# Optimization experiments

Measured on AMD Instinct MI355X. Metric: run time of the kernel, lower is better.

Reference implementation:

```python
import math
import jax, jax.numpy as jnp
from jax import lax
import numpy as np

D_MODEL = 2048
BATCH = 4
SEQ = 4096
DEPTH = 4

GRID_W = 64
CTX_LEN = 256
EPS = 1e-6
CONV_K = 3
CHUNK = 128
N_BRANCH = 4
BRANCH_WIDTH = D_MODEL // 2
SSD_INNER = BRANCH_WIDTH
SSD_HEAD_DIM = 64
SSD_HEADS = SSD_INNER // SSD_HEAD_DIM
SSD_GROUPS = 4
SSD_STATE = 128
SSD_CONV_CH = SSD_INNER + 2 * SSD_GROUPS * SSD_STATE
POOL_WIDTH = BRANCH_WIDTH
POOL_WINDOWS = (2, 4, 8, 16)
N_POOL = len(POOL_WINDOWS)
POOL_GROUP = POOL_WIDTH // N_POOL
SC_WIDTH = BRANCH_WIDTH
RET_V = BRANCH_WIDTH
RET_HEADS = 8
RET_V_HEAD = RET_V // RET_HEADS
RET_K_HEAD = RET_V_HEAD // 2
RET_QK = RET_HEADS * RET_K_HEAD
ROPE_BASE = 10000.0
D_FF = 256 * ((8 * D_MODEL // 3 + 255) // 256)
SPLIT_SIZES = (SSD_INNER, SSD_CONV_CH, SSD_HEADS, POOL_WIDTH, SC_WIDTH, SC_WIDTH, SC_WIDTH,
               RET_QK, RET_QK, RET_V, RET_V)
IN_COLS = sum(SPLIT_SIZES)
SPLIT_OFFSETS = tuple(int(o) for o in np.cumsum(SPLIT_SIZES)[:-1])


def rmsnorm(x, w):
    xf = x.astype(jnp.float32)
    y = xf * lax.rsqrt(jnp.mean(jnp.square(xf), axis=-1, keepdims=True) + EPS)
    return (y * w).astype(x.dtype)


def head_layernorm(y):
    yf = y.astype(jnp.float32)
    mu = jnp.mean(yf, axis=-1, keepdims=True)
    var = jnp.mean(jnp.square(yf - mu), axis=-1, keepdims=True)
    return ((yf - mu) * lax.rsqrt(var + EPS)).astype(y.dtype)


def modulate(h, shift, scale):
    return h * (1.0 + scale) + shift


def dwconv_centered(u, w):
    k_taps = w.shape[0]
    pad = k_taps // 2
    n = u.shape[1]
    up = jnp.pad(u, ((0, 0), (pad, pad), (0, 0)))
    y = up[:, 0:n] * w[0]
    for j in range(1, k_taps):
        y = y + up[:, j:j + n] * w[j]
    return y


def chunked_scan(q, k, v, log_a, h0):
    bsz, n, nh, dn = q.shape
    dp = v.shape[-1]
    nc = n // CHUNK
    f32 = jnp.float32
    qc = q.astype(f32).reshape(bsz, nc, CHUNK, nh, dn)
    kc = k.astype(f32).reshape(bsz, nc, CHUNK, nh, dn)
    vc = v.astype(f32).reshape(bsz, nc, CHUNK, nh, dp)
    cum = jnp.cumsum(log_a.astype(f32).reshape(bsz, nc, CHUNK, nh), axis=2)
    causal = jnp.tril(jnp.ones((CHUNK, CHUNK), dtype=bool))[None, None, :, :, None]
    seg = cum[:, :, :, None, :] - cum[:, :, None, :, :]
    decay = jnp.exp(jnp.where(causal, seg, -jnp.inf))
    scores = jnp.einsum('bcihn,bcjhn->bcijh', qc, kc) * decay
    y_intra = jnp.einsum('bcijh,bcjhp->bcihp', scores, vc)
    last = cum[:, :, -1:, :]
    w_in = jnp.exp(last - cum)
    states = jnp.einsum('bcjhn,bcjhp->bchnp', kc * w_in[..., None], vc)
    chunk_decay = jnp.exp(last[:, :, 0, :])

    def step(h, inp):
        s, d = inp
        return h * d[:, :, None, None] + s, h

    h_final, h_enter = lax.scan(step, h0.astype(f32),
                                (jnp.moveaxis(states, 1, 0), jnp.moveaxis(chunk_decay, 1, 0)))
    h_enter = jnp.moveaxis(h_enter, 0, 1)
    y_inter = jnp.einsum('bcihn,bchnp->bcihp', qc, h_enter) * jnp.exp(cum)[..., None]
    y = (y_intra + y_inter).reshape(bsz, n, nh, dp)
    return y.astype(q.dtype), h_final


def bidir_scan(q, k, v_f, v_b, la_f, la_b, h0_f, h0_b):
    y_f, h_f = chunked_scan(q, k, v_f, la_f, h0_f)
    fl = lambda a: jnp.flip(a, axis=1)
    y_b, h_b = chunked_scan(fl(q), fl(k), fl(v_b), fl(la_b), h0_b)
    return y_f + fl(y_b), h_f, h_b


def axial_rope(t, rows):
    dh = t.shape[-1]
    half = dh // 2
    quarter = half // 2
    f32 = jnp.float32
    row = jnp.repeat(jnp.arange(rows), GRID_W).astype(f32)
    col = jnp.tile(jnp.arange(GRID_W), rows).astype(f32)
    inv = ROPE_BASE ** (-jnp.arange(quarter, dtype=f32) / quarter)

    def rot(xp, pos):
        ang = pos[:, None] * inv[None, :]
        cos = jnp.cos(ang)[None, :, None, :]
        sin = jnp.sin(ang)[None, :, None, :]
        x1 = xp[..., :quarter].astype(f32)
        x2 = xp[..., quarter:].astype(f32)
        return jnp.concatenate([x1 * cos - x2 * sin, x1 * sin + x2 * cos], axis=-1)

    return jnp.concatenate([rot(t[..., :half], row), rot(t[..., half:], col)], axis=-1).astype(t.dtype)


def multiscale_pool(u, pool_w, pool_scale):
    bsz, n, _ = u.shape
    f32 = jnp.float32
    g = u.reshape(bsz, n, N_POOL, POOL_GROUP).astype(f32)
    cs = jnp.pad(jnp.cumsum(g, axis=1), ((0, 0), (1, 0), (0, 0), (0, 0)))
    t = jnp.arange(n)
    means = []
    for gi, win in enumerate(POOL_WINDOWS):
        lo = jnp.clip(t - win // 2, 0, n)
        hi = jnp.clip(t - win // 2 + win, 0, n)
        csg = cs[:, :, gi]
        s = csg[:, hi] - csg[:, lo]
        means.append(s / (hi - lo).astype(f32)[None, :, None])
    pooled = (jnp.stack(means, axis=2) - g).astype(u.dtype)
    y = jnp.einsum('blgc,gcd->blgd', pooled, pool_w)
    return y.reshape(bsz, n, POOL_WIDTH) * pool_scale


def stream_features(h, lp, rows):
    bsz, n, _ = h.shape
    f32 = jnp.float32
    u = h @ lp['w_in']
    z, xbc, dt_raw, pool_in, sc_b, sc_c, sc_x, rq, rk, rv, rg = jnp.split(u, SPLIT_OFFSETS, axis=-1)
    xbc = jax.nn.silu(dwconv_centered(xbc, lp['ssd_conv_w']) + lp['ssd_conv_b'])
    xs, bm, cm = jnp.split(xbc, (SSD_INNER, SSD_INNER + SSD_GROUPS * SSD_STATE), axis=-1)
    xh = xs.reshape(bsz, n, SSD_HEADS, SSD_HEAD_DIM)
    rep = SSD_HEADS // SSD_GROUPS
    bm = jnp.repeat(bm.reshape(bsz, n, SSD_GROUPS, SSD_STATE), rep, axis=2)
    cm = jnp.repeat(cm.reshape(bsz, n, SSD_GROUPS, SSD_STATE), rep, axis=2)
    dt = jax.nn.softplus(dt_raw.astype(f32)[:, :, None, :] + lp['ssd_dt_bias'].astype(f32))
    a = -jnp.exp(lp['ssd_a_log'].astype(f32))
    la = dt * a
    v = xh[:, :, None] * dt[..., None]
    ssd = (cm, bm, v[:, :, 0], v[:, :, 1], la[:, :, 0], la[:, :, 1])
    q = rq.reshape(bsz, n, RET_HEADS, RET_K_HEAD) * (RET_K_HEAD ** -0.5)
    k = rk.reshape(bsz, n, RET_HEADS, RET_K_HEAD)
    if rows is not None:
        q = axial_rope(q, rows)
        k = axial_rope(k, rows)
    vr = rv.reshape(bsz, n, RET_HEADS, RET_V_HEAD)
    la_r = jnp.broadcast_to(jax.nn.log_sigmoid(lp['ret_decay_logit'].astype(f32)), (bsz, n, 2, RET_HEADS))
    ret = (q, k, vr, vr, la_r[:, :, 0], la_r[:, :, 1])
    return dict(ssd=ssd, ret=ret, xh=xh, z=z, pool_in=pool_in, sc=(sc_b, sc_c, sc_x), rg=rg)


def mixer_out(h, f, y_ssd_scan, y_ret_scan, lp):
    bsz, n, _ = h.shape
    y = (y_ssd_scan + f['xh'] * lp['ssd_d'][:, None]).reshape(bsz, n, SSD_INNER)
    y_ssd = rmsnorm(y * jax.nn.silu(f['z']), lp['ssd_norm_w'])
    y_pool = multiscale_pool(f['pool_in'], lp['pool_w'], lp['pool_scale'])
    sc_b, sc_c, sc_x = f['sc']
    y_sc = sc_b * dwconv_centered(sc_c * sc_x, lp['sconv_w'])
    y_ret = jax.nn.silu(f['rg']) * head_layernorm(y_ret_scan).reshape(bsz, n, RET_V)
    merged = None
    for i, yb in enumerate((y_ssd, y_pool, y_sc, y_ret)):
        gate = jax.nn.sigmoid(h @ lp['w_gate'][i] + lp['b_gate'][i])
        term = gate * (yb @ lp['w_branch'][i])
        merged = term if merged is None else merged + term
    return merged @ lp['w_o']


def conv_ffn(h, lp):
    u = dwconv_centered(h @ lp['ffn_up'], lp['ffn_conv_w']) + lp['ffn_conv_b']
    a, b = jnp.split(u, 2, axis=-1)
    return (jax.nn.silu(a) * b) @ lp['ffn_down']


def setup_inputs(seed: int = 0) -> dict:
    key = jax.random.key(seed)
    k = jax.random.split(key, 28)
    f32 = jnp.float32
    L, D = DEPTH, D_MODEL

    def nrm(kk, shape, scale):
        return jax.random.normal(kk, shape, f32) * scale

    def gain(kk, shape):
        return 1.0 + nrm(kk, shape, 0.02)

    dt0 = jnp.exp(jax.random.uniform(k[11], (L, 2, SSD_HEADS), f32, math.log(1e-3), math.log(1e-1)))
    gam = 1.0 - jnp.exp2(-(5.0 + jnp.arange(RET_HEADS, dtype=f32)))
    gam_logit = jnp.log(gam) - jnp.log1p(-gam)
    return {
        'x': nrm(k[0], (BATCH, SEQ, D), 1.0),
        'c': nrm(k[1], (BATCH, D), 1.0),
        'ctx': nrm(k[2], (BATCH, CTX_LEN, D), 1.0),
        'c_ctx': nrm(k[3], (D,), 1.0),
        'w_mod': nrm(k[4], (L, D, 6 * D), 0.5 * D ** -0.5),
        'b_mod': nrm(k[5], (L, 6 * D), 0.01),
        'norm1_w': gain(k[6], (L, D)),
        'w_in': nrm(k[7], (L, D, IN_COLS), D ** -0.5),
        'ssd_conv_w': nrm(k[8], (L, CONV_K, SSD_CONV_CH), CONV_K ** -0.5),
        'ssd_conv_b': nrm(k[9], (L, SSD_CONV_CH), 0.01),
        'ssd_a_log': jnp.log(jax.random.uniform(k[10], (L, 2, SSD_HEADS), f32, 1.0, 16.0)),
        'ssd_dt_bias': dt0 + jnp.log(-jnp.expm1(-dt0)),
        'ssd_d': 1.0 + nrm(k[12], (L, SSD_HEADS), 0.1),
        'ssd_norm_w': gain(k[13], (L, SSD_INNER)),
        'pool_w': nrm(k[14], (L, N_POOL, POOL_GROUP, POOL_GROUP), POOL_GROUP ** -0.5),
        'pool_scale': gain(k[15], (L, POOL_WIDTH)),
        'sconv_w': nrm(k[16], (L, CONV_K, SC_WIDTH), CONV_K ** -0.5),
        'ret_decay_logit': jnp.broadcast_to(gam_logit, (L, 2, RET_HEADS)) + nrm(k[17], (L, 2, RET_HEADS), 0.05),
        'w_branch': nrm(k[18], (L, N_BRANCH, BRANCH_WIDTH, D), BRANCH_WIDTH ** -0.5),
        'w_gate': nrm(k[19], (L, N_BRANCH, D, D), D ** -0.5),
        'b_gate': nrm(k[20], (L, N_BRANCH, D), 0.01),
        'w_o': nrm(k[21], (L, D, D), D ** -0.5),
        'norm2_w': gain(k[22], (L, D)),
        'ffn_up': nrm(k[23], (L, D, 2 * D_FF), D ** -0.5),
        'ffn_conv_w': nrm(k[24], (L, CONV_K, 2 * D_FF), CONV_K ** -0.5),
        'ffn_conv_b': nrm(k[25], (L, 2 * D_FF), 0.01),
        'ffn_down': nrm(k[26], (L, D_FF, D), D_FF ** -0.5),
        'final_norm_w': gain(k[27], (D,)),
    }


def reference(x, c, ctx, c_ctx, w_mod, b_mod, norm1_w, w_in, ssd_conv_w, ssd_conv_b, ssd_a_log,
              ssd_dt_bias, ssd_d, ssd_norm_w, pool_w, pool_scale, sconv_w, ret_decay_logit,
              w_branch, w_gate, b_gate, w_o, norm2_w, ffn_up, ffn_conv_w, ffn_conv_b, ffn_down,
              final_norm_w):
    bsz, n_lat, _ = x.shape
    rows = n_lat // GRID_W
    xl, xc = x, ctx
    ssd0 = jnp.zeros((bsz, SSD_HEADS, SSD_STATE, SSD_HEAD_DIM), jnp.float32)
    ret0 = jnp.zeros((bsz, RET_HEADS, RET_K_HEAD, RET_V_HEAD), jnp.float32)
# ... rest of the reference not shown
```

## Files before the change

### kernel.hip

```cpp
#include <hip/hip_runtime.h>
#include <cstdio>
#include <cstdint>

#ifndef MK_PER_PHASE
#define MK_PER_PHASE 0
#endif

namespace pg8 {
#define PG8_LAS __attribute__((address_space(3)))
typedef unsigned short bf16_t;
typedef short bf16x8 __attribute__((ext_vector_type(8)));
typedef float f32x4 __attribute__((ext_vector_type(4)));
typedef unsigned u32x4 __attribute__((ext_vector_type(4)));
constexpr int BM = 256, BK = 64, HALF = 128, HTB = HALF * BK * 2, STAGE_BYTES = 8 * HTB, NXCD = 8, WGM = 8;

__host__ __device__ __forceinline__ int lds_byte(int r, int c) { const int st = (r >> 4) * 2 + (c >> 5), rr = r & 15, cc = c & 31, ob = rr * 64 + cc * 2; return st * 1024 + (ob ^ (((ob >> 9) & 1) << 5)); }
__host__ __device__ __forceinline__ void stage_rc(int b, int& R, int& C) { const int st = b / 1024, sb = b % 1024, swz = sb ^ (((sb >> 9) & 1) << 5); R = (st >> 1) * 16 + swz / 64; C = (st & 1) * 32 + (swz % 64) / 2; }
__host__ __device__ __forceinline__ int perm32(int rho) { const int n = rho >> 4, i = rho & 15; return 8 * (i >> 2) + 4 * n + (i & 3); }

struct Unit { int pm, pn, sub; };
struct Gemm { const char* A; const char* B; size_t a_tile, a_pn, a_sub, b_tile, b_sub; int lda, ldb, K; };

template <int NSUB> struct TileOrder {
    int nM, nN, nwg, G, c, wgm;
    __device__ __forceinline__ void init(int nM_, int nN_, int G_, int c_, int wgm_ = 4) { nM = nM_; nN = nN_; nwg = nM * nN; G = G_; c = c_; wgm = wgm_; }
    __device__ __forceinline__ bool next(int i, Unit& u) const {
        const int sub = i % NSUB; const long L = (long)(i / NSUB) * G + c; if (L >= nwg) return false;
        int wgid = (int)L; { const int q = nwg / NXCD, r = nwg % NXCD, xcd = wgid % NXCD, off = wgid / NXCD; wgid = (xcd < r ? xcd * (q + 1) : r * (q + 1) + (xcd - r) * q) + off; }
        const int nig = wgm * nN, gid = wgid / nig, fm = gid * wgm, gsz = (nM - fm) < wgm ? (nM - fm) : wgm;
        u.pm = fm + ((wgid % nig) % gsz); u.pn = (wgid % nig) / gsz; u.sub = sub; return true;
    }
};

template <int NSUB> struct SplitOrder {
    int nM, nN, pm0, G, c;
    __device__ __forceinline__ void init(int nM_, int nN_, int pm0_, int G_, int c_) { nM = nM_; nN = nN_; pm0 = pm0_; G = G_; c = c_; }
    __device__ __forceinline__ bool next(int i, Unit& u) const {
        const int j = i * G + c; if (j >= nM * nN * NSUB) return false;
        const int tile = j / NSUB; u.sub = j % NSUB; u.pm = pm0 + tile / nN; u.pn = tile % nN; return true;
    }
};
typedef __bf16 bf16x2_t __attribute__((ext_vector_type(2)));
typedef float f32x2_t __attribute__((ext_vector_type(2)));
__device__ __forceinline__ unsigned cvt_pk_bf16(float lo, float hi) { const f32x2_t v = {lo, hi}; return __builtin_bit_cast(unsigned, __builtin_convertvector(v, bf16x2_t)); }

template <class Epi, class Sched>
__device__ __forceinline__ void gemm_phase(PG8_LAS unsigned char* lds, const Gemm g, const Sched& S, const Epi& E) {
    int tid_ = threadIdx.x; asm volatile("" : "+v"(tid_));
    const int tid = tid_, wid = __builtin_amdgcn_readfirstlane(tid >> 6), lane = tid & 63, wr = wid >> 2, wc = wid & 3, fr = lane & 15, fq = lane >> 4;
    const int K = g.K, nt = K / BK;
    unsigned voffA[2], voffB[2];
#pragma unroll
    for (int i = 0; i < 2; ++i) { int R, C; stage_rc(tid * 16 + i * 8192, R, C); const int Rb = Epi::PERM ? ((R & ~31) + perm32(R & 31)) : R;
        voffA[i] = (unsigned)(R * g.lda + C) * 2u; voffB[i] = (unsigned)(Rb * g.ldb + C) * 2u; }
    const size_t kstep = (size_t)(BK * 2);
    const size_t hstepA = (size_t)HALF * g.lda * 2, hstepB = (size_t)HALF * g.ldb * 2;
    const unsigned ldsw = (unsigned)wid * 1024u;
    const int aoff = lds_byte(wr * 64 + fr, fq * 8), boff = lds_byte(wc * 32 + fr, fq * 8);
#define PG8_SA(b, h) (((b) * 2 + (h)) * HTB)
#define PG8_SB(b, h) ((4 + (b) * 2 + (h)) * HTB)
#define PG8_STAGE(bufoff, gbase, voff) do { _Pragma("unroll") for (int _i = 0; _i < 2; ++_i) \
        __builtin_amdgcn_global_load_lds((const unsigned*)((const char*)(gbase) + (voff)[_i]), (PG8_LAS unsigned*)(lds + (bufoff) + ldsw + _i * 8192), 16, 0, 0); } while (0)
#define PG8_LDA(dst, b, h) do { _Pragma("unroll") for (int m = 0; m < 4; ++m) _Pragma("unroll") for (int k = 0; k < 2; ++k) dst[m][k] = *(const PG8_LAS bf16x8*)(lds + PG8_SA(b, h) + aoff + m * 2048 + k * 1024); } while (0)
#define PG8_LDB(dst, b, h) do { _Pragma("unroll") for (int n = 0; n < 2; ++n) _Pragma("unroll") for (int k = 0; k < 2; ++k) dst[n][k] = *(const PG8_LAS bf16x8*)(lds + PG8_SB(b, h) + boff + n * 2048 + k * 1024); } while (0)
#define PG8_MMA(ai, bj, At, Bt) do { __builtin_amdgcn_s_setprio(1); _Pragma("unroll") for (int m = 0; m < 4; ++m) _Pragma("unroll") for (int n = 0; n < 2; ++n) _Pragma("unroll") for (int k = 0; k < 2; ++k) \
        acc[ai][bj][m][n] = __builtin_amdgcn_mfma_f32_16x16x32_bf16(Bt[n][k], At[m][k], acc[ai][bj][m][n], 0, 0, 0); __builtin_amdgcn_s_setprio(0); } while (0)
#define PG8_WAIT_V(n) asm volatile("s_waitcnt vmcnt(" #n ")" ::: "memory")
#define PG8_WAIT_L(n) asm volatile("s_waitcnt lgkmcnt(" #n ")" ::: "memory")
#define PG8_BAR __builtin_amdgcn_s_barrier()
#define PG8_SCHED __builtin_amdgcn_sched_barrier(0)
    Unit cur, nxt; int ui = 0;
    if (!S.next(0, cur)) return;
    if constexpr (Epi::PRE) E.pre(lds, cur, wid, lane, 0);
    f32x4 acc[2][2][4][2];
#pragma unroll
    for (int a = 0; a < 2; ++a)
#pragma unroll
        for (int b = 0; b < 2; ++b)
#pragma unroll
            for (int m = 0; m < 4; ++m)
#pragma unroll
                for (int n = 0; n < 2; ++n) acc[a][b][m][n] = (f32x4){0.f, 0.f, 0.f, 0.f};
    bf16x8 At[4][2], B0[2][2], B1[2][2];
    const char* cA = g.A + (size_t)cur.pm * g.a_tile + (size_t)cur.pn * g.a_pn + (size_t)cur.sub * g.a_sub;
    const char* cB = g.B + (size_t)cur.pn * g.b_tile + (size_t)cur.sub * g.b_sub;
    PG8_STAGE(PG8_SB(0, 0), cB, voffB); PG8_STAGE(PG8_SB(0, 1), cB + hstepB, voffB); PG8_STAGE(PG8_SA(0, 0), cA, voffA); PG8_STAGE(PG8_SA(0, 1), cA + hstepA, voffA);
    if (wr == 1) PG8_BAR;
    PG8_WAIT_V(2); PG8_BAR;
    PG8_STAGE(PG8_SB(1, 0), cB + kstep, voffB); PG8_STAGE(PG8_SA(1, 0), cA + kstep, voffA); PG8_STAGE(PG8_SB(1, 1), cB + hstepB + kstep, voffB);
    PG8_WAIT_V(6); PG8_BAR;
    for (;;) {
        const bool has_next = S.next(ui + 1, nxt);
        const char* nA = has_next ? g.A + (size_t)nxt.pm * g.a_tile + (size_t)nxt.pn * g.a_pn + (size_t)nxt.sub * g.a_sub : cA;
        const char* nB = has_next ? g.B + (size_t)nxt.pn * g.b_tile + (size_t)nxt.sub * g.b_sub : cB;
        for (int t = 0; t < nt; t += 2) {
            const bool last = (t == nt - 2);
            const char* a1 = cA + (size_t)(t + 1) * kstep;
            const char* a2 = last ? nA : cA + (size_t)(t + 2) * kstep; const char* b2 = last ? nB : cB + (size_t)(t + 2) * kstep;
            const char* a3 = a2 + kstep; const char* b3 = b2 + kstep;
            PG8_LDB(B0, 0, 0); PG8_LDB(B1, 0, 1); PG8_SCHED; PG8_LDA(At, 0, 0); PG8_STAGE(PG8_SA(1, 1), a1 + hstepA, voffA);
            PG8_WAIT_V(8); PG8_WAIT_L(0); PG8_BAR; PG8_MMA(0, 0, At, B0); PG8_MMA(0, 1, At, B1); PG8_BAR; PG8_SCHED;
            PG8_LDA(At, 0, 1); PG8_STAGE(PG8_SB(0, 0), b2, voffB); PG8_STAGE(PG8_SB(0, 1), b2 + hstepB, voffB); PG8_STAGE(PG8_SA(0, 0), a2, voffA);
            PG8_WAIT_V(8); PG8_WAIT_L(0); PG8_BAR; PG8_MMA(1, 0, At, B0); PG8_MMA(1, 1, At, B1); PG8_BAR; PG8_SCHED;
            PG8_LDB(B0, 1, 0); PG8_LDB(B1, 1, 1); PG8_SCHED; PG8_LDA(At, 1, 0); PG8_STAGE(PG8_SA(0, 1), a2 + hstepA, voffA);
            PG8_WAIT_V(8); PG8_WAIT_L(0); PG8_BAR; PG8_MMA(0, 0, At, B0); PG8_MMA(0, 1, At, B1); PG8_BAR; PG8_SCHED;
            PG8_LDA(At, 1, 1); PG8_STAGE(PG8_SB(1, 0), b3, voffB); PG8_STAGE(PG8_SB(1, 1), b3 + hstepB, voffB); PG8_STAGE(PG8_SA(1, 0), a3, voffA);
            PG8_WAIT_V(8); PG8_WAIT_L(0); PG8_BAR; PG8_MMA(1, 0, At, B0); PG8_MMA(1, 1, At, B1); PG8_BAR; PG8_SCHED;
        }
        if (wr == 0) PG8_BAR;
        bool zero_acc = true;
        if constexpr (Epi::PRE) E(acc, cur, wr, wc, fr, fq, lds, ui & 1);
        else if constexpr (Epi::CHAIN) zero_acc = E(acc, cur, wr, wc, fr, fq); else E(acc, cur, wr, wc, fr, fq);
        if (!has_next) break;
        if (zero_acc) {
#pragma unroll
        for (int a = 0; a < 2; ++a)
#pragma unroll
            for (int b = 0; b < 2; ++b)
#pragma unroll
                for (int m = 0; m < 4; ++m)
#pragma unroll
                    for (int n = 0; n < 2; ++n) acc[a][b][m][n] = (f32x4){0.f, 0.f, 0.f, 0.f};
        }
        cur = nxt; cA = nA; cB = nB; ++ui;
        if constexpr (Epi::PRE) E.pre(lds, cur, wid, lane, ui & 1);
        if (wr == 1) PG8_BAR;
    }
    PG8_WAIT_V(0);
    PG8_BAR;
#undef PG8_SA
#undef PG8_SB
#undef PG8_STAGE
#undef PG8_LDA
#undef PG8_LDB
#undef PG8_MMA
#undef PG8_WAIT_V
#undef PG8_WAIT_L
#undef PG8_BAR
#undef PG8_SCHED
}
}

constexpr int NWAVES = 8;
constexpr int D = 2048, NB = 4, SEQ = 4096, CTX = 256, DEPTH = 4;
constexpr int ML = NB * SEQ;
constexpr int MC = NB * CTX;
constexpr int M = ML + MC;
constexpr int UC = 10240;
constexpr int NIG = 10496 + 8192;
constexpr int DFF = 5632, UPC = 2 * DFF;
constexpr int IN_COLS = 10256;
constexpr float EPS = 1e-6f;
constexpr int U_Z = 0, U_XBC = 1024, U_POOL = 3072, U_SCB = 4096, U_SCC = 5120, U_SCX = 6144, U_RQ = 7168, U_RK = 7680, U_RV = 8192, U_RG = 9216;

constexpr size_t MiB = 1u << 20;
constexpr size_t WS_CTL = 0, CTL_ZERO_BYTES = 128 * 1024;
constexpr size_t WS_MOD = 1 * MiB;
constexpr size_t WS_ROPE = WS_MOD + (size_t)DEPTH * 5 * 12288 * 4;
constexpr size_t WS_X = 2 * MiB;
constexpr size_t WS_H = WS_X + 136 * MiB;
constexpr size_t WS_WIG = WS_H + 68 * MiB;
constexpr size_t WS_WB = WS_WIG + 73 * MiB;
constexpr size_t WS_WO = WS_WB + 16 * MiB;
constexpr size_t WS_WUP = WS_WO + 8 * MiB;
constexpr size_t WS_WDN = WS_WUP + 44 * MiB;
constexpr size_t WS_WPOOL = WS_WDN + 22 * MiB;
constexpr size_t W_SPAN = WS_WPOOL + 1 * MiB - WS_WIG;
constexpr size_t WS_U = WS_WIG + 2 * W_SPAN;
constexpr size_t WS_DT = WS_U + 340 * MiB;
constexpr size_t WS_G = WS_DT + 2 * MiB;
constexpr size_t WS_UP = WS_U;
constexpr size_t WS_CUMA = WS_G + 140 * MiB;
constexpr size_t WS_DTA = WS_CUMA + 4 * MiB;
constexpr size_t WS_PART = WS_G + 152 * MiB;
constexpr size_t WS_XBCA = WS_G + 272 * MiB;
constexpr size_t WS_RQK = WS_XBCA + 68 * MiB;
constexpr size_t WS_YS = WS_RQK + 34 * MiB;
constexpr size_t WS_YB = WS_YS + 136 * MiB;
constexpr size_t WS_POOLED = WS_YB + 136 * MiB;
constexpr size_t WS_MERGED = WS_POOLED + 34 * MiB;
constexpr size_t WS_MRG32 = WS_XBCA;
constexpr size_t WS_ACT = WS_XBCA;
constexpr size_t WS_END = WS_MERGED + 68 * MiB;
static_assert(WS_UP + (size_t)M * UPC * 2 <= WS_XBCA, "UP overlay");
static_assert(WS_DTA + 4 * MiB <= WS_PART && WS_PART + 32 * MiB <= WS_XBCA, "PART");
static_assert(WS_UP + (size_t)M * UPC * 2 <= WS_CUMA && WS_DTA + 4 * MiB <= WS_XBCA && (size_t)2 * 16 * M * 4 <= 4 * MiB, "cum/dt arrays");
static_assert(WS_ACT + (size_t)M * DFF * 2 <= WS_YB, "ACT overlay");
static_assert(WS_MRG32 + (size_t)M * D * 4 <= WS_YS + 34 * MiB, "MRG32 overlay");
static_assert(WS_ROPE + 8192 <= WS_X, "mod/rope");
constexpr size_t YS_STRIDE = (size_t)M * 1024;

constexpr int CW_TMO = 0, CW_CODE = 1, CW_BAR = 4096, CW_Q = 16384, CW_FIN = 20480;

constexpr int RING_OFF = 0, RING_BYTES = 131072;
constexpr int LDSCTL_OFF = RING_BYTES, MISC_OFF = LDSCTL_OFF + 320;
constexpr int LDS_BYTES = 147456;

#define GAS __attribute__((address_space(1)))
#define LAS __attribute__((address_space(3)))
typedef unsigned short bf16;
typedef unsigned v4u __attribute__((ext_vector_type(4)));
typedef unsigned v2u __attribute__((ext_vector_type(2)));
typedef float f32x4 __attribute__((ext_vector_type(4)));
typedef float f32x16 __attribute__((ext_vector_type(16)));
typedef short bf16x8 __attribute__((ext_vector_type(8)));
typedef GAS unsigned gu32;
#define RLX_AGENT __ATOMIC_RELAXED, __HIP_MEMORY_SCOPE_AGENT
#define LDS_WAIT() asm volatile("s_waitcnt lgkmcnt(0)" ::: "memory")
#define VM_WAIT() asm volatile("s_waitcnt vmcnt(0)" ::: "memory")
__device__ __forceinline__ unsigned f2bf(float f) { return (unsigned)__builtin_bit_cast(unsigned short, (__bf16)f); }
__device__ __forceinline__ unsigned pk2(float lo, float hi) { return pg8::cvt_pk_bf16(lo, hi); }
__device__ __forceinline__ float bflo(unsigned w) { return __builtin_bit_cast(float, w << 16); }
__device__ __forceinline__ float bfhi(unsigned w) { return __builtin_bit_cast(float, w & 0xffff0000u); }
__device__ __forceinline__ float bf1(unsigned short b) { return __builtin_bit_cast(float, (unsigned)b << 16); }
__device__ __forceinline__ void unpack8(const v4u w, float (&f)[8]) { f[0] = bflo(w.x); f[1] = bfhi(w.x); f[2] = bflo(w.y); f[3] = bfhi(w.y); f[4] = bflo(w.z); f[5] = bfhi(w.z); f[6] = bflo(w.w); f[7] = bfhi(w.w); }
__device__ __forceinline__ v4u pack8(const float (&f)[8]) { v4u w; w.x = pk2(f[0], f[1]); w.y = pk2(f[2], f[3]); w.z = pk2(f[4], f[5]); w.w = pk2(f[6], f[7]); return w; }
__device__ __forceinline__ float sigmoidf_(float x) { return __builtin_amdgcn_rcpf(1.0f + __expf(-x)); }
__device__ __forceinline__ float siluf_(float x) { return x * sigmoidf_(x); }
__device__ __forceinline__ float softplusf_(float x) { return fmaxf(x, 0.f) + log1pf(expf(-fabsf(x))); }
__device__ __forceinline__ float wave_sum(float v) {
#pragma unroll
    for (int o = 1; o < 64; o <<= 1) v += __shfl_xor(v, o);
    return v;
}

#define XB_TMO      128
#define XB_XCNT(j)  (256  + 64 * (j))
#define XB_XSUB(j)  (1280 + 64 * (j))
#define XB_XGEN(j)  (2304 + 64 * (j))
#define XB_TOP      3328
#define XB_TOPGEN   3392
#define XCD_BAR_WORDS 3456
#define XB_SPIN_CAP (1u << 18)
__device__ __forceinline__ unsigned xb_ld(unsigned* p)              { return __hip_atomic_load(p, __ATOMIC_RELAXED, __HIP_MEMORY_SCOPE_AGENT); }
__device__ __forceinline__ unsigned xb_add(unsigned* p, unsigned v) { return __hip_atomic_fetch_add(p, v, __ATOMIC_RELAXED, __HIP_MEMORY_SCOPE_AGENT); }
__device__ __forceinline__ unsigned xb_xcc_id() { return (unsigned)__builtin_amdgcn_s_getreg((3 << 11) | 20) & 0xFu; }
#define XB_SPIN(cond, bar) do { unsigned _sp = 0; while (cond) { __builtin_amdgcn_s_sleep(1); \
    if ((++_sp & 255u) == 0u) { if (xb_ld(&(bar)[XB_TMO])) break; if (_sp > XB_SPIN_CAP) { atomicAdd(&(bar)[XB_TMO], 1u); break; } } } } while (0)
struct XcdBarrier { unsigned* bar; unsigned x; volatile LAS unsigned* st; };
__device__ __forceinline__ XcdBarrier xcd_barrier_post(unsigned* bar, volatile LAS unsigned* st) {
    XcdBarrier b; b.bar = bar; b.x = xb_xcc_id(); b.st = st;
    if (threadIdx.x == 0) (void)xb_add(&bar[XB_XCNT(b.x)], 1u);
    return b;
}
__device__ __forceinline__ void xcd_barrier_complete(unsigned* bar, unsigned x, unsigned& nloc, unsigned& nx) {
    const unsigned G = gridDim.x * gridDim.y * gridDim.z;
    unsigned sum, cnt, mine, sp = 0u;
    for (;;) {
        sum = 0u; cnt = 0u; mine = 0u;
#pragma unroll
        for (unsigned j = 0; j < 16; ++j) { const unsigned c = xb_ld(&bar[XB_XCNT(j)]); sum += c; cnt += (c > 0u) ? 1u : 0u; mine = (j == x) ? c : mine; }
        if (sum == G) break;
        __builtin_amdgcn_s_sleep(1);
        if ((++sp & 255u) == 0u) { if (xb_ld(&bar[XB_TMO])) break; if (sp > XB_SPIN_CAP) { atomicAdd(&bar[XB_TMO], 1u); break; } }
    }
    nloc = mine > 0u ? mine : 1u; nx = cnt > 0u ? cnt : 1u;
}
__device__ __forceinline__ void xcd_barrier(const XcdBarrier& b) {
    asm volatile("s_waitcnt vmcnt(0)" ::: "memory");
    __syncthreads();
    if (threadIdx.x == 0) {
        unsigned* bar = b.bar;
        __builtin_amdgcn_s_waitcnt(0);
        unsigned nloc = b.st[0], nx = b.st[1];
        if (nloc == 0u) { xcd_barrier_complete(bar, b.x, nloc, nx); b.st[0] = nloc; b.st[1] = nx; }
        const unsigned old = xb_add(&bar[XB_XSUB(b.x)], 1u);
        const unsigned gen = old / nloc;
        if (old + 1u == (gen + 1u) * nloc) {
            __builtin_amdgcn_fence(__ATOMIC_RELEASE, "agent");
            asm volatile("s_waitcnt vmcnt(0)" ::: "memory");
            const unsigned og = xb_add(&bar[XB_TOP], 1u);
            const unsigned tg = og / nx;
            if (og + 1u == (tg + 1u) * nx) xb_add(&bar[XB_TOPGEN], 1u);
            else XB_SPIN(xb_ld(&bar[XB_TOPGEN]) == tg, bar);
            __builtin_amdgcn_fence(__ATOMIC_ACQUIRE, "agent");
            xb_add(&bar[XB_XGEN(b.x)], 1u);
            asm volatile("s_waitcnt vmcnt(0)" ::: "memory");
        } else {
            XB_SPIN(xb_ld(&bar[XB_XGEN(b.x)]) == gen, bar);
            __builtin_amdgcn_fence(__ATOMIC_ACQUIRE, "agent");
            asm volatile("s_waitcnt vmcnt(0)" ::: "memory");
        }
    }
    __syncthreads();
}

struct Args {
    const float* in[28];
    float* out; unsigned char* ws;
    int ph_lo, ph_hi, variant, pad;
};
struct Frame {
    LAS unsigned char* lds;
    int tid, lane, wave, G, bid, variant;
    unsigned char* ws;
    const float* const* in;
};
__device__ __forceinline__ void frame_refresh(Frame& F) {
    int t = threadIdx.x; asm volatile("" : "+v"(t)); F.tid = t; F.lane = t & 63; F.wave = __builtin_amdgcn_readfirstlane(t >> 6);
    int b = blockIdx.x; asm volatile("" : "+s"(b)); F.bid = b;
}
enum { I_X = 0, I_C, I_CTX, I_CCTX, I_WMOD, I_BMOD, I_NORM1, I_WIN, I_SSDCW, I_SSDCB, I_SSDALOG, I_SSDDTB, I_SSDD, I_SSDNW, I_POOLW, I_POOLS, I_SCONVW, I_RETDL,
       I_WBR, I_WGATE, I_BGATE, I_WO, I_NORM2, I_FFNUP, I_FFNCW, I_FFNCB, I_FFNDN, I_FNW };

__device__ __forceinline__ void seq_bounds(int row, int& s0, int& s1) {
    if (row < ML) { s0 = row & ~(SEQ - 1); s1 = s0 + SEQ; } else { s0 = ML + ((row - ML) & ~(CTX - 1)); s1 = s0 + CTX; }
// ... 406 lines not shown
#pragma unroll
            for (int kk = 0; kk < 4; ++kk) {
                fv[kk] = tr_frag(lds + O_V, RSV, pb, kk, lane);
                fs[kk] = *(const LAS bf16x8*)(lds + O_S + (ib * 32 + r) * RSJ + (kk * 16 + 8 * hh) * 2);
            }
#pragma unroll
            for (int kk = 0; kk < DN / 16; ++kk) {
                fh[kk] = *(const LAS bf16x8*)(lds + O_HST + (pb * 32 + r) * RSQ + (kk * 16 + 8 * hh) * 2);
                fq[kk] = *(const LAS bf16x8*)(lds + O_Q + (ib * 32 + r) * RSQ + (kk * 16 + 8 * hh) * 2);
            }
            __builtin_amdgcn_sched_barrier(0);
#pragma unroll
            for (int kk = 0; kk < 4; ++kk) a1 = MFMA32(fv[kk], fs[kk], a1);
#pragma unroll
            for (int kk = 0; kk < DN / 16; ++kk) a2 = MFMA32(fh[kk], fq[kk], a2);
            const int i = ib * 32 + r; const float ei = __expf(*(const LAS float*)(lds + O_CUM + 4 * i));
            const int row = row_of(st, i);
#pragma unroll
            for (int g4 = 0; g4 < 4; ++g4) {
                const int p0 = pb * 32 + 8 * g4 + 4 * hh;
                v2u o; o.x = pk2(a1[4 * g4 + 0] + ei * a2[4 * g4 + 0], a1[4 * g4 + 1] + ei * a2[4 * g4 + 1]); o.y = pk2(a1[4 * g4 + 2] + ei * a2[4 * g4 + 2], a1[4 * g4 + 3] + ei * a2[4 * g4 + 3]);
                *(v2u*)(YS + (size_t)row * 1024 + ycol + p0) = o;
            }
        }
        {
            const int nb = w / (DP / 32), pb = w % (DP / 32);
#pragma unroll
            for (int i = 0; i < 16; ++i) Hs[i] *= dcy;
            bf16x8 fk[4], fw[4];
#pragma unroll
            for (int kk = 0; kk < 4; ++kk) {
                fk[kk] = tr_frag(lds + O_K2, RSK2, nb, kk, lane);
                fw[kk] = tr_frag(lds + O_VW, RSV, pb, kk, lane);
            }
            __builtin_amdgcn_sched_barrier(0);
#pragma unroll
            for (int kk = 0; kk < 4; ++kk) Hs = MFMA32(fk[kk], fw[kk], Hs);
            SCAN_BAR();
#pragma unroll
            for (int g4 = 0; g4 < 4; ++g4) {
                const int n0 = nb * 32 + 8 * g4 + 4 * hh;
                v2u o; o.x = pk2(Hs[4 * g4 + 0], Hs[4 * g4 + 1]); o.y = pk2(Hs[4 * g4 + 2], Hs[4 * g4 + 3]);
                *(LAS v2u*)(lds + O_HST + (pb * 32 + r) * RSQ + n0 * 2) = o;
            }
        }
    }
    }
    __syncthreads();
#undef SCAN_PREFETCH
}

__device__ __forceinline__ void phase_fin(Frame& F, int l, int nrows) {
    frame_refresh(F);
    const bf16* U = (const bf16*)(F.ws + WS_U); const bf16* YS = (const bf16*)(F.ws + WS_YS); bf16* YB = (bf16*)(F.ws + WS_YB);
    const float* nw = F.in[I_SSDNW] + (size_t)l * 1024; const float* dskp = F.in[I_SSDD] + (size_t)l * 16; const bf16* XBCA = (const bf16*)(F.ws + WS_XBCA);
    const int gw = F.bid * NWAVES + F.wave, NGW = F.G * NWAVES, lane = F.lane;
    for (int row = gw; row < nrows; row += NGW) {
        {
            float g[2][8]; float ss = 0.f;
#pragma unroll
            for (int k = 0; k < 2; ++k) { const int c = k * 512 + 8 * lane; float yf[8], yb[8], z[8];
                unpack8(*(const v4u*)(YS + (size_t)row * 1024 + c), yf); unpack8(*(const v4u*)(YS + YS_STRIDE + (size_t)row * 1024 + c), yb); unpack8(*(const v4u*)(U + (size_t)row * UC + U_Z + c), z);
                float xs[8]; unpack8(*(const v4u*)(XBCA + (size_t)row * 2048 + c), xs); const float dsk = dskp[c >> 6];
#pragma unroll
                for (int e = 0; e < 8; ++e) { g[k][e] = (yf[e] + yb[e] + dsk * xs[e]) * siluf_(z[e]); ss += g[k][e] * g[k][e]; } }
            const float rs = rsqrtf(wave_sum(ss) * (1.0f / 1024.0f) + EPS);
#pragma unroll
            for (int k = 0; k < 2; ++k) { const int c = k * 512 + 8 * lane; float wv[8], o[8]; ld8f(nw + c, wv);
#pragma unroll
                for (int e = 0; e < 8; ++e) o[e] = g[k][e] * rs * wv[e];
                *(v4u*)(YB + (size_t)row * 1024 + c) = pack8(o); }
        }
        {
            const int c = 16 * lane; float v[16];
            { float a[8], b2[8]; unpack8(*(const v4u*)(YS + 2 * YS_STRIDE + (size_t)row * 1024 + c), a); unpack8(*(const v4u*)(YS + 3 * YS_STRIDE + (size_t)row * 1024 + c), b2);
#pragma unroll
              for (int e = 0; e < 8; ++e) v[e] = a[e] + b2[e];
              unpack8(*(const v4u*)(YS + 2 * YS_STRIDE + (size_t)row * 1024 + c + 8), a); unpack8(*(const v4u*)(YS + 3 * YS_STRIDE + (size_t)row * 1024 + c + 8), b2);
#pragma unroll
              for (int e = 0; e < 8; ++e) v[8 + e] = a[e] + b2[e]; }
            float s = 0.f;
#pragma unroll
            for (int e = 0; e < 16; ++e) s += v[e];
            s += __shfl_xor(s, 1); s += __shfl_xor(s, 2); s += __shfl_xor(s, 4);
            const float mu = s * (1.0f / 128.0f); float q = 0.f;
#pragma unroll
            for (int e = 0; e < 16; ++e) { v[e] -= mu; q += v[e] * v[e]; }
            q += __shfl_xor(q, 1); q += __shfl_xor(q, 2); q += __shfl_xor(q, 4);
            const float rs = rsqrtf(q * (1.0f / 128.0f) + EPS);
            float g0[8], g1[8], o0[8], o1[8]; unpack8(*(const v4u*)(U + (size_t)row * UC + U_RG + c), g0); unpack8(*(const v4u*)(U + (size_t)row * UC + U_RG + c + 8), g1);
#pragma unroll
            for (int e = 0; e < 8; ++e) { o0[e] = siluf_(g0[e]) * v[e] * rs; o1[e] = siluf_(g1[e]) * v[8 + e] * rs; }
            *(v4u*)(YB + 3 * YS_STRIDE + (size_t)row * 1024 + c) = pack8(o0); *(v4u*)(YB + 3 * YS_STRIDE + (size_t)row * 1024 + c + 8) = pack8(o1);
        }
    }
}

__device__ __forceinline__ v4u ldedge(const bf16* EDGE, int blk, int j, int h, int c, bool ok) { return ok ? *(const v4u*)(EDGE + ((size_t)(blk * 4 + j) * 2 + h) * DFF + c) : (v4u){0u, 0u, 0u, 0u}; }
__device__ __forceinline__ void phase_ffnfix(Frame& F, int l, int nrows) {
    frame_refresh(F);
    const bf16* EDGE = (const bf16*)(F.ws + WS_UP); bf16* ACT = (bf16*)(F.ws + WS_ACT);
    const int gw = F.bid * NWAVES + F.wave, NGW = F.G * NWAVES, lane = F.lane;
    const int ntask = (nrows / 64) * 11;
    for (int task = gw; task < ntask; task += NGW) {
        const int blk = task / 11, cb = task % 11, c = cb * 512 + lane * 8, r0 = blk * 64; int s0, s1; seq_bounds(r0, s0, s1);
        const bool hp = r0 > s0, hn = r0 + 64 < s1;
        float wa0[8], wa1[8], wa2[8], ba[8], wb0[8], wb1[8], wb2[8], bb[8];
        const float* cw = F.in[I_FFNCW] + (size_t)l * 3 * UPC; const float* cbp = F.in[I_FFNCB] + (size_t)l * UPC;
        v4u ra[6], rb[6];
        ra[0] = ldedge(EDGE, blk - 1, 3, 0, c, hp); ra[1] = ldedge(EDGE, blk, 0, 0, c, true); ra[2] = ldedge(EDGE, blk, 1, 0, c, true);
        ra[3] = ldedge(EDGE, blk, 2, 0, c, true); ra[4] = ldedge(EDGE, blk, 3, 0, c, true); ra[5] = ldedge(EDGE, blk + 1, 0, 0, c, hn);
        rb[0] = ldedge(EDGE, blk - 1, 3, 1, c, hp); rb[1] = ldedge(EDGE, blk, 0, 1, c, true); rb[2] = ldedge(EDGE, blk, 1, 1, c, true);
        rb[3] = ldedge(EDGE, blk, 2, 1, c, true); rb[4] = ldedge(EDGE, blk, 3, 1, c, true); rb[5] = ldedge(EDGE, blk + 1, 0, 1, c, hn);
        ld8f(cw + c, wa0); ld8f(cw + UPC + c, wa1); ld8f(cw + 2 * UPC + c, wa2); ld8f(cbp + c, ba);
        ld8f(cw + DFF + c, wb0); ld8f(cw + UPC + DFF + c, wb1); ld8f(cw + 2 * UPC + DFF + c, wb2); ld8f(cbp + DFF + c, bb);
#pragma unroll
        for (int j = 0; j < 2; ++j) {
            float p[8], q[8], n[8], o[8], a[8];
            unpack8(ra[3 * j], p); unpack8(ra[3 * j + 1], q); unpack8(ra[3 * j + 2], n);
#pragma unroll
            for (int e = 0; e < 8; ++e) a[e] = siluf_(wa0[e] * p[e] + wa1[e] * q[e] + wa2[e] * n[e] + ba[e]);
            unpack8(rb[3 * j], p); unpack8(rb[3 * j + 1], q); unpack8(rb[3 * j + 2], n);
#pragma unroll
            for (int e = 0; e < 8; ++e) o[e] = a[e] * (wb0[e] * p[e] + wb1[e] * q[e] + wb2[e] * n[e] + bb[e]);
            *(v4u*)(ACT + (size_t)(r0 + 63 * j) * DFF + c) = pack8(o);
        }
    }
}

using pg8::f32x4; using pg8::Unit; using pg8::HALF; using pg8::BM;
struct EpiInGate {
    static constexpr bool PERM = true, CHAIN = false, PRE = false;
    bf16* U; float* DT; unsigned char* G; const float* bg; int pn0;
    __device__ __forceinline__ void operator()(const f32x4 (&acc)[2][2][4][2], const Unit& u, int wr, int wc, int fr, int fq) const {
        const int row0 = u.pm * BM + wr * 64 + fr, pn = u.pn + pn0;
        if (pn < 40) {
            const int col0 = pn * BM + wc * 32 + 8 * fq;
#pragma unroll
            for (int ai = 0; ai < 2; ++ai)
#pragma unroll
                for (int m = 0; m < 4; ++m) { bf16* rowp = U + (size_t)(row0 + ai * HALF + m * 16) * UC + col0;
#pragma unroll
                    for (int bj = 0; bj < 2; ++bj) { const f32x4 v0 = acc[ai][bj][m][0], v1 = acc[ai][bj][m][1];
                        v4u w; w.x = pg8::cvt_pk_bf16(v0[0], v0[1]); w.y = pg8::cvt_pk_bf16(v0[2], v0[3]); w.z = pg8::cvt_pk_bf16(v1[0], v1[1]); w.w = pg8::cvt_pk_bf16(v1[2], v1[3]);
                        *(v4u*)(rowp + bj * HALF) = w; } }
        } else if (pn == 40) {
            if (wc == 0 && fq < 2) {
#pragma unroll
                for (int ai = 0; ai < 2; ++ai)
#pragma unroll
                    for (int m = 0; m < 4; ++m) { float* rp = DT + (size_t)(row0 + ai * HALF + m * 16) * 16 + 8 * fq; *(f32x4*)rp = acc[ai][0][m][0]; *(f32x4*)(rp + 4) = acc[ai][0][m][1]; }
            }
        } else {
            const int col0 = (pn - 41) * BM + wc * 32 + 8 * fq;
            f32x4 bv[2][2];
#pragma unroll
            for (int bj = 0; bj < 2; ++bj)
#pragma unroll
                for (int n = 0; n < 2; ++n) bv[bj][n] = *(const f32x4*)(bg + col0 + bj * HALF + 4 * n) * -1.44269504f;
            constexpr float QC = 1.0f / 255.99f;
#pragma unroll
            for (int ai = 0; ai < 2; ++ai)
#pragma unroll
                for (int m = 0; m < 4; ++m) { unsigned char* rowp = G + (size_t)(row0 + ai * HALF + m * 16) * 8192 + col0;
#pragma unroll
                    for (int bj = 0; bj < 2; ++bj) {
                        unsigned q[8];
#pragma unroll
                        for (int e = 0; e < 4; ++e) {
                            const float e0 = __builtin_amdgcn_exp2f(__builtin_fmaf(acc[ai][bj][m][0][e], -1.44269504f, bv[bj][0][e])), e1 = __builtin_amdgcn_exp2f(__builtin_fmaf(acc[ai][bj][m][1][e], -1.44269504f, bv[bj][1][e]));
                            q[e] = (unsigned)__builtin_amdgcn_rcpf(__builtin_fmaf(e0, QC, QC)); q[4 + e] = (unsigned)__builtin_amdgcn_rcpf(__builtin_fmaf(e1, QC, QC)); }
                        v2u w; w.x = q[0] | (q[1] << 8) | (q[2] << 16) | (q[3] << 24); w.y = q[4] | (q[5] << 8) | (q[6] << 16) | (q[7] << 24);
                        *(v2u*)(rowp + bj * HALF) = w; } }
        }
    }
};
template <bool SCALE> struct EpiBf16 {
    static constexpr bool PERM = true, CHAIN = false, PRE = false;
    bf16* O; int ldc; const float* scale;
    __device__ __forceinline__ int operator()(const f32x4 (&acc)[2][2][4][2], const Unit& u, int wr, int wc, int fr, int fq) const {
        const int row0 = u.pm * BM + wr * 64 + fr, col0 = u.pn * BM + wc * 32 + 8 * fq;
        f32x4 sv[2][2];
        if (SCALE) {
#pragma unroll
            for (int bj = 0; bj < 2; ++bj)
#pragma unroll
                for (int n = 0; n < 2; ++n) sv[bj][n] = *(const f32x4*)(scale + col0 + bj * HALF + 4 * n);
        }
#pragma unroll
        for (int ai = 0; ai < 2; ++ai)
#pragma unroll
            for (int m = 0; m < 4; ++m) { bf16* rowp = O + (size_t)(row0 + ai * HALF + m * 16) * ldc + col0;
#pragma unroll
                for (int bj = 0; bj < 2; ++bj) { f32x4 v0 = acc[ai][bj][m][0], v1 = acc[ai][bj][m][1];
                    if (SCALE) { v0 = v0 * sv[bj][0]; v1 = v1 * sv[bj][1]; }
                    v4u w; w.x = pg8::cvt_pk_bf16(v0[0], v0[1]); w.y = pg8::cvt_pk_bf16(v0[2], v0[3]); w.z = pg8::cvt_pk_bf16(v1[0], v1[1]); w.w = pg8::cvt_pk_bf16(v1[2], v1[3]);
                    *(v4u*)(rowp + bj * HALF) = w; } }
        return 16;
    }
};
struct EpiFfn {
    static constexpr bool PERM = true, CHAIN = false, PRE = true;
    bf16* ACT; bf16* EDGE; const float* cw; const float* cb;
    static __device__ __forceinline__ float fshr1(float t, float x, float w) { asm("v_fmac_f32_dpp %0, %1, %2 row_shr:1 row_mask:0xf bank_mask:0xf bound_ctrl:0" : "+v"(t) : "v"(x), "v"(w)); return t; }
    static __device__ __forceinline__ float fshl1(float t, float x, float w) { asm("v_fmac_f32_dpp %0, %1, %2 row_shl:1 row_mask:0xf bank_mask:0xf bound_ctrl:0" : "+v"(t) : "v"(x), "v"(w)); return t; }
    static __device__ __forceinline__ float fror1(float t, float x, float w) { asm("v_fmac_f32_dpp %0, %1, %2 row_ror:1 row_mask:0xf bank_mask:0xf" : "+v"(t) : "v"(x), "v"(w)); return t; }
    static __device__ __forceinline__ float fror15(float t, float x, float w) { asm("v_fmac_f32_dpp %0, %1, %2 row_ror:15 row_mask:0xf bank_mask:0xf" : "+v"(t) : "v"(x), "v"(w)); return t; }
    template <int M> static __device__ __forceinline__ f32x4 conv4(const f32x4 (&x)[4][2], int n, const f32x4 (&w)[4], const f32x4 we0, const f32x4 we2) {
        f32x4 r;
#pragma unroll
        for (int e = 0; e < 4; ++e) { const float c = x[M][n][e];
            float t = __builtin_fmaf(w[1][e], c, w[3][e]);
            t = fshr1(t, c, w[0][e]);
            t = fshl1(t, c, w[2][e]);
            if (M > 0) t = fror1(t, x[M > 0 ? M - 1 : 0][n][e], we0[e]);
            if (M < 3) t = fror15(t, x[M < 3 ? M + 1 : 3][n][e], we2[e]);
            r[e] = t; }
        return r;
    }
    template <int M> __device__ __forceinline__ v2u act4(const f32x4 (&xa)[4][2], const f32x4 (&xb)[4][2], int n, const f32x4 (&wa)[4], const f32x4 (&wb)[4], const f32x4 wae0, const f32x4 wae2, const f32x4 wbe0, const f32x4 wbe2) const {
        const f32x4 va = conv4<M>(xa, n, wa, wae0, wae2), vb = conv4<M>(xb, n, wb, wbe0, wbe2);
        float o[4];
#pragma unroll
        for (int e = 0; e < 4; ++e) o[e] = va[e] * __builtin_amdgcn_rcpf(1.0f + __builtin_amdgcn_exp2f(va[e] * -1.44269504f)) * vb[e];
        v2u r; r.x = pk2(o[0], o[1]); r.y = pk2(o[2], o[3]); return r;
    }
    static constexpr int WOFF = 131072 + 320 + 2048;
    __device__ __forceinline__ void pre(PG8_LAS unsigned char* lds, const Unit& u, int wid, int lane, int par) const {
        if (wid < 4) {
            const int a = 2 * wid + (lane >> 5), k = a & 3;
            const float* src = (k < 3 ? cw + k * UPC : cb) + (a >> 2) * DFF + u.pn * 128 + (lane & 31) * 4;
            __builtin_amdgcn_global_load_lds((const unsigned*)src, (PG8_LAS unsigned*)(lds + WOFF + par * 4096 + wid * 1024), 16, 0, 0);
        }
    }
    __device__ __forceinline__ void operator()(const f32x4 (&acc)[2][2][4][2], const Unit& u, int wr, int wc, int fr, int fq, PG8_LAS unsigned char* lds, int par) const {
        const int row0 = u.pm * BM + wr * 64 + fr, c0 = u.pn * 128 + wc * 32 + 8 * fq;
        const float e0 = fr == 0 ? 1.f : 0.f, e15 = fr == 15 ? 1.f : 0.f;
#pragma unroll
        for (int ai = 0; ai < 2; ++ai) {
            const int blk = u.pm * 4 + ai * 2 + wr;
            if (fr < 2 || fr >= 14) {
                const int j = fr < 2 ? fr : fr - 12;
                const f32x4 a0 = fr < 2 ? acc[ai][0][0][0] : acc[ai][0][3][0], a1 = fr < 2 ? acc[ai][0][0][1] : acc[ai][0][3][1];
                const f32x4 b0 = fr < 2 ? acc[ai][1][0][0] : acc[ai][1][3][0], b1 = fr < 2 ? acc[ai][1][0][1] : acc[ai][1][3][1];
                bf16* ep = EDGE + ((size_t)(blk * 4 + j) * 2) * DFF + c0;
                v4u w; w.x = pk2(a0[0], a0[1]); w.y = pk2(a0[2], a0[3]); w.z = pk2(a1[0], a1[1]); w.w = pk2(a1[2], a1[3]); *(v4u*)ep = w;
                w.x = pk2(b0[0], b0[1]); w.y = pk2(b0[2], b0[3]); w.z = pk2(b1[0], b1[1]); w.w = pk2(b1[2], b1[3]); *(v4u*)(ep + DFF) = w;
            }
        }
        __builtin_amdgcn_sched_barrier(0);
        const PG8_LAS float* wl = (const PG8_LAS float*)(lds + WOFF + par * 4096) + wc * 32 + 8 * fq;
#pragma unroll
        for (int ai = 0; ai < 2; ++ai) {
            v2u carry[4];
#pragma unroll
            for (int n = 0; n < 2; ++n) {
                f32x4 wa[4], wb[4];
#pragma unroll
                for (int k = 0; k < 4; ++k) { wa[k] = *(const PG8_LAS f32x4*)(wl + k * 128 + 4 * n); wb[k] = *(const PG8_LAS f32x4*)(wl + (4 + k) * 128 + 4 * n); }
                const f32x4 wae0 = wa[0] * e0, wae2 = wa[2] * e15, wbe0 = wb[0] * e0, wbe2 = wb[2] * e15;
                v2u r[4];
                r[0] = act4<0>(acc[ai][0], acc[ai][1], n, wa, wb, wae0, wae2, wbe0, wbe2); r[1] = act4<1>(acc[ai][0], acc[ai][1], n, wa, wb, wae0, wae2, wbe0, wbe2);
                r[2] = act4<2>(acc[ai][0], acc[ai][1], n, wa, wb, wae0, wae2, wbe0, wbe2); r[3] = act4<3>(acc[ai][0], acc[ai][1], n, wa, wb, wae0, wae2, wbe0, wbe2);
#pragma unroll
                for (int m = 0; m < 4; ++m) {
                    if (n == 0) carry[m] = r[m];
                    else { v4u w; w.x = carry[m].x; w.y = carry[m].y; w.z = r[m].x; w.w = r[m].y; *(v4u*)(ACT + (size_t)(row0 + ai * HALF + m * 16) * DFF + c0) = w; }
                }
                __builtin_amdgcn_sched_barrier(0);
            }
        }
    }
};
struct EpiBranch {
    static constexpr bool PERM = true, CHAIN = true, PRE = false;
    const unsigned char* G; bf16* MERGED; int skip;
    static __device__ __forceinline__ void deq8(const v2u w, float (&g)[8]) {
        g[0] = (float)(w.x & 0xffu); g[1] = (float)((w.x >> 8) & 0xffu); g[2] = (float)((w.x >> 16) & 0xffu); g[3] = (float)(w.x >> 24);
        g[4] = (float)(w.y & 0xffu); g[5] = (float)((w.y >> 8) & 0xffu); g[6] = (float)((w.y >> 16) & 0xffu); g[7] = (float)(w.y >> 24);
#pragma unroll
        for (int e = 0; e < 8; ++e) g[e] = (g[e] + 0.5f) * (1.0f / 256.0f);
    }
    __device__ __forceinline__ bool operator()(f32x4 (&acc)[2][2][4][2], const Unit& u, int wr, int wc, int fr, int fq) const {
        const int row0 = u.pm * BM + wr * 64 + fr, col0 = u.pn * BM + wc * 32 + 8 * fq, sub = u.sub;
        const int subn = sub < 3 ? sub + 1 : sub;
        if (skip) return sub == 3;
        v2u gv[2][4][2], hv[2][4][2];
#pragma unroll
        for (int ai = 0; ai < 2; ++ai)
#pragma unroll
            for (int m = 0; m < 4; ++m)
#pragma unroll
                for (int bj = 0; bj < 2; ++bj) { const unsigned char* gp = G + (size_t)(row0 + ai * HALF + m * 16) * 8192 + col0 + bj * HALF;
                    gv[ai][m][bj] = *(const v2u*)(gp + sub * 2048); hv[ai][m][bj] = *(const v2u*)(gp + subn * 2048); }
#pragma unroll
        for (int ai = 0; ai < 2; ++ai)
#pragma unroll
            for (int m = 0; m < 4; ++m)
#pragma unroll
                for (int bj = 0; bj < 2; ++bj) {
                    float g[8], h[8]; deq8(gv[ai][m][bj], g); deq8(hv[ai][m][bj], h);
                    if (sub < 3) {
#pragma unroll
                        for (int e = 0; e < 8; ++e) g[e] = g[e] * __builtin_amdgcn_rcpf(h[e]);
                    }
                    f32x4& v0 = acc[ai][bj][m][0]; f32x4& v1 = acc[ai][bj][m][1];
                    v0[0] *= g[0]; v0[1] *= g[1]; v0[2] *= g[2]; v0[3] *= g[3]; v1[0] *= g[4]; v1[1] *= g[5]; v1[2] *= g[6]; v1[3] *= g[7];
                    if (sub == 3) { v4u w; w.x = pg8::cvt_pk_bf16(v0[0], v0[1]); w.y = pg8::cvt_pk_bf16(v0[2], v0[3]); w.z = pg8::cvt_pk_bf16(v1[0], v1[1]); w.w = pg8::cvt_pk_bf16(v1[2], v1[3]);
                        *(v4u*)(MERGED + (size_t)(row0 + ai * HALF + m * 16) * 2048 + col0 + bj * HALF) = w; }
                }
        return sub == 3;
    }
};
struct EpiResid {
    static constexpr bool PERM = false, CHAIN = false, PRE = false;
    float* X; const float* modl; int goff, skip;
    __device__ __forceinline__ void operator()(const f32x4 (&acc)[2][2][4][2], const Unit& u, int wr, int wc, int fr, int fq) const {
        if (skip) return;
        const int row0 = u.pm * BM + wr * 64 + fr, col0 = u.pn * BM + wc * 32 + 4 * fq;
        const float* gp = modl + (size_t)(u.pm < 64 ? (u.pm >> 4) : 4) * 12288 + goff + col0;
        f32x4 gv[2][2];
#pragma unroll
        for (int bj = 0; bj < 2; ++bj)
#pragma unroll
            for (int n = 0; n < 2; ++n) gv[bj][n] = *(const f32x4*)(gp + bj * HALF + n * 16);
#pragma unroll
        for (int ai = 0; ai < 2; ++ai) {
            f32x4 xv[4][2][2];
#pragma unroll
            for (int m = 0; m < 4; ++m)
#pragma unroll
                for (int bj = 0; bj < 2; ++bj)
#pragma unroll
                    for (int n = 0; n < 2; ++n) xv[m][bj][n] = *(const f32x4*)(X + (size_t)(row0 + ai * HALF + m * 16) * D + col0 + bj * HALF + n * 16);
#pragma unroll
            for (int m = 0; m < 4; ++m)
#pragma unroll
                for (int bj = 0; bj < 2; ++bj)
#pragma unroll
                    for (int n = 0; n < 2; ++n) *(f32x4*)(X + (size_t)(row0 + ai * HALF + m * 16) * D + col0 + bj * HALF + n * 16) = xv[m][bj][n] + gv[bj][n] * acc[ai][bj][m][n];
        }
    }
};

struct EpiPart {
    static constexpr bool PERM = false, CHAIN = false, PRE = false;
    float* PART; const float* modl; int goff;
    __device__ __forceinline__ int operator()(const f32x4 (&acc)[2][2][4][2], const Unit& u, int wr, int wc, int fr, int fq) const {
        const int row0 = (u.pm - 64) * BM + wr * 64 + fr, col0 = u.pn * BM + wc * 32 + 4 * fq;
        const float* gp = modl + (size_t)4 * 12288 + goff + col0;
// ... 189 lines not shown
```

Before: 12.81 ms.

## Defer FFN-up epilogue stores into next tile's main loop and use DPP wave reductions

The ConvFFN up-projection epilogue now stores only the first half of its activation rows immediately. The second half is held in registers and written out with inline-asm global stores spread across the first iterations of the next tile's K loop, with a flush after the last tile. This is meant to overlap epilogue store traffic with MFMA work. Separately, the wave and 8-lane reductions switch from shfl_xor chains to DPP, swizzle and readlane sequences to cut LDS-permute latency. The deferral adds register pressure and hand-written branchy asm, and its pointer-stride arithmetic has to exactly match the tile row layout.

```diff
diff --git a/kernel.hip b/kernel.hip
--- a/kernel.hip
+++ b/kernel.hip
@@ -72,6 +72,13 @@
     Unit cur, nxt; int ui = 0;
     if (!S.next(0, cur)) return;
     if constexpr (Epi::PRE) E.pre(lds, cur, wid, lane, 0);
+    constexpr int ND = 4, NP = 8 - ND;
+    u32x4 pend[NP]; char* pptr = nullptr; int plim = 0; size_t prow = 0;
+    if constexpr (Epi::PRE) {
+#pragma unroll
+        for (int j = 0; j < NP; ++j) pend[j] = (u32x4){0u, 0u, 0u, 0u};
+        prow = E.rowbytes();
+    }
     f32x4 acc[2][2][4][2];
 #pragma unroll
     for (int a = 0; a < 2; ++a)
@@ -99,6 +106,12 @@
             const char* a2 = last ? nA : cA + (size_t)(t + 2) * kstep; const char* b2 = last ? nB : cB + (size_t)(t + 2) * kstep;
             const char* a3 = a2 + kstep; const char* b3 = b2 + kstep;
             PG8_LDB(B0, 0, 0); PG8_LDB(B1, 0, 1); PG8_SCHED; PG8_LDA(At, 0, 0); PG8_STAGE(PG8_SA(1, 1), a1 + hstepA, voffA);
+            if constexpr (Epi::PRE) {
+                asm volatile("s_cmp_lt_u32 %2, %3\n\ts_cbranch_scc0 1f\n\tglobal_store_dwordx4 %0, %1, off\n\ts_nop 3\n1:" :: "v"(pptr), "v"(pend[0]), "s"(t), "s"(plim) : "memory", "scc");
+#pragma unroll
+                for (int j = 0; j < NP - 1; ++j) pend[j] = pend[j + 1];
+                pptr += (size_t)(t == 2 * (3 - ND) ? 80 : 16) * prow;
+            }
             PG8_WAIT_V(8); PG8_WAIT_L(0); PG8_BAR; PG8_MMA(0, 0, At, B0); PG8_MMA(0, 1, At, B1); PG8_BAR; PG8_SCHED;
             PG8_LDA(At, 0, 1); PG8_STAGE(PG8_SB(0, 0), b2, voffB); PG8_STAGE(PG8_SB(0, 1), b2 + hstepB, voffB); PG8_STAGE(PG8_SA(0, 0), a2, voffA);
             PG8_WAIT_V(8); PG8_WAIT_L(0); PG8_BAR; PG8_MMA(1, 0, At, B0); PG8_MMA(1, 1, At, B1); PG8_BAR; PG8_SCHED;
@@ -109,7 +122,12 @@
         }
         if (wr == 0) PG8_BAR;
         bool zero_acc = true;
-        if constexpr (Epi::PRE) E(acc, cur, wr, wc, fr, fq, lds, ui & 1);
+        if constexpr (Epi::PRE) { int fr2 = fr, fq2 = fq; asm volatile("" : "+v"(fr2), "+v"(fq2));
+            E(acc, cur, wr, wc, fr2, fq2, lds, ui & 1, pend, pptr); plim = 2 * NP;
+            if (!has_next) {
+#pragma unroll
+                for (int j = ND; j < 8; ++j) *(u32x4*)(pptr + (size_t)(((j >> 2) * 128 + (j & 3) * 16) - ((ND >> 2) * 128 + (ND & 3) * 16)) * prow) = pend[j - ND];
+            } }
         else if constexpr (Epi::CHAIN) zero_acc = E(acc, cur, wr, wc, fr, fq); else E(acc, cur, wr, wc, fr, fq);
         if (!has_next) break;
         if (zero_acc) {
@@ -218,10 +236,12 @@
 __device__ __forceinline__ float sigmoidf_(float x) { return __builtin_amdgcn_rcpf(1.0f + __expf(-x)); }
 __device__ __forceinline__ float siluf_(float x) { return x * sigmoidf_(x); }
 __device__ __forceinline__ float softplusf_(float x) { return fmaxf(x, 0.f) + log1pf(expf(-fabsf(x))); }
+template <int CTRL> __device__ __forceinline__ float dppf(float v) { return __builtin_bit_cast(float, __builtin_amdgcn_update_dpp(0, __builtin_bit_cast(int, v), CTRL, 0xf, 0xf, true)); }
+__device__ __forceinline__ float red8(float v) { v += dppf<0xB1>(v); v += dppf<0x4E>(v); v += dppf<0x141>(v); return v; }
 __device__ __forceinline__ float wave_sum(float v) {
-#pragma unroll
-    for (int o = 1; o < 64; o <<= 1) v += __shfl_xor(v, o);
-    return v;
+    v = red8(v); v += dppf<0x140>(v);
+    v += __builtin_bit_cast(float, __builtin_amdgcn_ds_swizzle(__builtin_bit_cast(int, v), 0x401F));
+    return __builtin_bit_cast(float, __builtin_amdgcn_readlane(__builtin_bit_cast(int, v), 0)) + __builtin_bit_cast(float, __builtin_amdgcn_readlane(__builtin_bit_cast(int, v), 32));
 }
 
 #define XB_TMO      128
@@ -794,11 +814,11 @@
             float s = 0.f;
 #pragma unroll
             for (int e = 0; e < 16; ++e) s += v[e];
-            s += __shfl_xor(s, 1); s += __shfl_xor(s, 2); s += __shfl_xor(s, 4);
+            s = red8(s);
             const float mu = s * (1.0f / 128.0f); float q = 0.f;
 #pragma unroll
             for (int e = 0; e < 16; ++e) { v[e] -= mu; q += v[e] * v[e]; }
-            q += __shfl_xor(q, 1); q += __shfl_xor(q, 2); q += __shfl_xor(q, 4);
+            q = red8(q);
             const float rs = rsqrtf(q * (1.0f / 128.0f) + EPS);
             float g0[8], g1[8], o0[8], o1[8]; unpack8(*(const v4u*)(U + (size_t)row * UC + U_RG + c), g0); unpack8(*(const v4u*)(U + (size_t)row * UC + U_RG + c + 8), g1);
 #pragma unroll
@@ -937,6 +957,7 @@
         for (int e = 0; e < 4; ++e) o[e] = va[e] * __builtin_amdgcn_rcpf(1.0f + __builtin_amdgcn_exp2f(va[e] * -1.44269504f)) * vb[e];
         v2u r; r.x = pk2(o[0], o[1]); r.y = pk2(o[2], o[3]); return r;
     }
+    static __device__ __forceinline__ size_t rowbytes() { return (size_t)DFF * 2; }
     static constexpr int WOFF = 131072 + 320 + 2048;
     __device__ __forceinline__ void pre(PG8_LAS unsigned char* lds, const Unit& u, int wid, int lane, int par) const {
         if (wid < 4) {
@@ -945,7 +966,7 @@
             __builtin_amdgcn_global_load_lds((const unsigned*)src, (PG8_LAS unsigned*)(lds + WOFF + par * 4096 + wid * 1024), 16, 0, 0);
         }
     }
-    __device__ __forceinline__ void operator()(const f32x4 (&acc)[2][2][4][2], const Unit& u, int wr, int wc, int fr, int fq, PG8_LAS unsigned char* lds, int par) const {
+    __device__ __forceinline__ void operator()(const f32x4 (&acc)[2][2][4][2], const Unit& u, int wr, int wc, int fr, int fq, PG8_LAS unsigned char* lds, int par, pg8::u32x4 (&pend)[4], char*& pptr) const {
         const int row0 = u.pm * BM + wr * 64 + fr, c0 = u.pn * 128 + wc * 32 + 8 * fq;
         const float e0 = fr == 0 ? 1.f : 0.f, e15 = fr == 15 ? 1.f : 0.f;
 #pragma unroll
@@ -961,6 +982,7 @@
             }
         }
         __builtin_amdgcn_sched_barrier(0);
+        pptr = (char*)(ACT + (size_t)(row0 + 128) * DFF + c0);
         const PG8_LAS float* wl = (const PG8_LAS float*)(lds + WOFF + par * 4096) + wc * 32 + 8 * fq;
 #pragma unroll
         for (int ai = 0; ai < 2; ++ai) {
@@ -977,7 +999,7 @@
 #pragma unroll
                 for (int m = 0; m < 4; ++m) {
                     if (n == 0) carry[m] = r[m];
-                    else { v4u w; w.x = carry[m].x; w.y = carry[m].y; w.z = r[m].x; w.w = r[m].y; *(v4u*)(ACT + (size_t)(row0 + ai * HALF + m * 16) * DFF + c0) = w; }
+                    else { v4u w; w.x = carry[m].x; w.y = carry[m].y; w.z = r[m].x; w.w = r[m].y; if (ai == 0) *(v4u*)(ACT + (size_t)(row0 + m * 16) * DFF + c0) = w; else pend[m] = w; }
                 }
                 __builtin_amdgcn_sched_barrier(0);
             }
```

Result: no change. 12.80 ms (-0.1%).
